# Optimization experiments

Measured on AMD Instinct MI355X. Metric: run time of the kernel, lower is better.

The kernel has to match this reference:

```python
"""Two-layer hybrid streaming-encoder trunk with parallel head groups (Hymba-style).

Each layer is a single mixer sub-layer with DeepNorm post-normalisation and adaLN
conditioning:
    shift, scale, gate = Linear(silu(c))
    h  = x * (1 + scale) + shift
    p  = h @ W_in                       (one combined projection, columns split among groups)
    yA = PoolMix(a) * silu(gA)          multi-scale trailing-mean pooling, 4 channel groups
    yB = u * (W_s LN(v) + b) * silu(gB) chunked spatial gating, 4 heads, 128-position blocks
    yC = StickBreak(q, k, v) * silu(gC) stick-breaking attention, 8 heads
    x  = LayerNorm(alpha * x + gate * concat(yA, yB, yC) @ W_out)
Inputs:  x (BATCH, SEQ, D_MODEL), c (BATCH, D_MODEL), per-layer weights stacked on DEPTH.
Output:  (BATCH, SEQ, D_MODEL).
"""
import jax, jax.numpy as jnp
from jax import lax
import numpy as np

D_MODEL = 1024
BATCH = 32
SEQ = 2048
DEPTH = 2

CHUNK = 64
HEAD_DIM = 64
POOL_WIDTH = D_MODEL // 4
POOL_WINDOWS = (2, 4, 8, 16)
POOL_GROUPS = len(POOL_WINDOWS)
POOL_GROUP_DIM = POOL_WIDTH // POOL_GROUPS
SGU_WIDTH = D_MODEL // 4
SGU_HEADS = SGU_WIDTH // HEAD_DIM
SGU_BLOCK = 2 * CHUNK
SB_WIDTH = D_MODEL - POOL_WIDTH - SGU_WIDTH
SB_HEADS = SB_WIDTH // HEAD_DIM
ATTN_BLOCK = 2 * CHUNK
IN_WIDTHS = (POOL_WIDTH, POOL_WIDTH,
             SGU_WIDTH, SGU_WIDTH, SGU_WIDTH,
             SB_WIDTH, SB_WIDTH, SB_WIDTH, SB_WIDTH)
IN_WIDTH = sum(IN_WIDTHS)
DN_ALPHA = (2 * DEPTH) ** 0.25
DN_BETA = (8 * DEPTH) ** -0.25
LN_EPS = 1e-5


def _layer_norm(x, g, b):
    xf = x.astype(jnp.float32)
    mu = jnp.mean(xf, axis=-1, keepdims=True)
    var = jnp.mean(jnp.square(xf - mu), axis=-1, keepdims=True)
    y = (xf - mu) * lax.rsqrt(var + LN_EPS)
    return (y * g.astype(jnp.float32) + b.astype(jnp.float32)).astype(x.dtype)


def _pool_mixer(a, w, scale):
    """a: (B,S,POOL_WIDTH). Trailing mean over window w_g minus the token, per-group linear, per-channel scale."""
    B, S, _ = a.shape
    af = a.astype(jnp.float32)
    cs = jnp.cumsum(af, axis=1)
    pos = jnp.arange(S)
    means = []
    for g, win in enumerate(POOL_WINDOWS):
        csg = cs[..., g * POOL_GROUP_DIM:(g + 1) * POOL_GROUP_DIM]
        lag = jnp.pad(csg, ((0, 0), (win, 0), (0, 0)))[:, :S]
        cnt = jnp.minimum(pos + 1, win).astype(jnp.float32)[None, :, None]
        means.append((csg - lag) / cnt)
    mean = jnp.stack(means, axis=2)
    d = (mean - af.reshape(B, S, POOL_GROUPS, POOL_GROUP_DIM)).astype(a.dtype)
    y = jnp.einsum('bsgc,gcd->bsgd', d, w).reshape(B, S, POOL_WIDTH)
    return y * scale


def _spatial_gating(u, v, ln_g, ln_b, w_s, b_s):
    """u, v: (B,S,SGU_WIDTH). u * (W_s LN(v) + b) inside 128-position blocks, chunk-causal mask."""
    B, S, _ = u.shape
    v = _layer_norm(v, ln_g, ln_b)
    t = jnp.arange(SGU_BLOCK)
    mask = (t[None, :] // CHUNK) <= (t[:, None] // CHUNK)
    w = jnp.where(mask[None], w_s, 0.0)
    vb = v.reshape(B, S // SGU_BLOCK, SGU_BLOCK, SGU_HEADS, HEAD_DIM)
    mixed = jnp.einsum('hts,bnshd->bnthd', w, vb) + b_s.T[None, None, :, :, None]
    return u * mixed.reshape(B, S, SGU_WIDTH)


def _stick_breaking(q, k, v):
    """q,k,v: (B,S,SB_WIDTH). A[t,s] = beta[t,s] * prod_{s<j<t}(1-beta[t,j]), s<t, no softmax."""
    B, S, _ = q.shape
    q = q.reshape(B, S, SB_HEADS, HEAD_DIM).transpose(0, 2, 1, 3)
    k = k.reshape(B, S, SB_HEADS, HEAD_DIM).transpose(0, 2, 1, 3)
    v = v.reshape(B, S, SB_HEADS, HEAD_DIM).transpose(0, 2, 1, 3)
    inv_sqrt_d = HEAD_DIM ** -0.5
    outs = []
    for i in range(S // ATTN_BLOCK):
        start = i * ATTN_BLOCK
        end = start + ATTN_BLOCK
        qb = q[:, :, start:end]
        kb = k[:, :, :end]
        vb = v[:, :, :end]
        z = jnp.einsum('bhtd,bhsd->bhts', qb, kb).astype(jnp.float32) * inv_sqrt_d
        tpos = start + jnp.arange(ATTN_BLOCK)
        spos = jnp.arange(end)
        mask = spos[None, :] < tpos[:, None]
        log_beta = jax.nn.log_sigmoid(z)
        log_1m_beta = jnp.where(mask, log_beta - z, 0.0)
        later = lax.cumsum(log_1m_beta, axis=3, reverse=True) - log_1m_beta
        a = jnp.where(mask, jnp.exp(log_beta + later), 0.0)
        outs.append(jnp.einsum('bhts,bhsd->bhtd', a.astype(v.dtype), vb))
    o = jnp.concatenate(outs, axis=2)
    return o.transpose(0, 2, 1, 3).reshape(B, S, SB_WIDTH)


def setup_inputs(seed: int = 0) -> dict:
    key = jax.random.key(seed)
    ks = jax.random.split(key, 16)
    f32 = jnp.float32
    nrm = lambda k, shape, s: jax.random.normal(k, shape, f32) * s
    x = jax.random.normal(ks[0], (BATCH, SEQ, D_MODEL), f32)
    c = jax.random.normal(ks[1], (BATCH, D_MODEL), f32)
    w_in = nrm(ks[2], (DEPTH, D_MODEL, IN_WIDTH), D_MODEL ** -0.5)
    pool_w = nrm(ks[3], (DEPTH, POOL_GROUPS, POOL_GROUP_DIM, POOL_GROUP_DIM), POOL_GROUP_DIM ** -0.5)
    pool_scale = 1.0 + nrm(ks[4], (DEPTH, POOL_WIDTH), 0.05)
    sgu_ln_g = 1.0 + nrm(ks[5], (DEPTH, SGU_WIDTH), 0.02)
    sgu_ln_b = nrm(ks[6], (DEPTH, SGU_WIDTH), 0.02)
    sgu_w = nrm(ks[7], (DEPTH, SGU_HEADS, SGU_BLOCK, SGU_BLOCK), SGU_BLOCK ** -0.5)
    sgu_b = 1.0 + nrm(ks[8], (DEPTH, SGU_HEADS, SGU_BLOCK), 0.02)
    w_out = nrm(ks[9], (DEPTH, D_MODEL, D_MODEL), DN_BETA * D_MODEL ** -0.5)
    ada_w = nrm(ks[10], (DEPTH, D_MODEL, 3 * D_MODEL), D_MODEL ** -0.5)
    ada_b = nrm(ks[11], (DEPTH, 3 * D_MODEL), 0.02)
    ln_g = 1.0 + nrm(ks[12], (DEPTH, D_MODEL), 0.02)
    ln_b = nrm(ks[13], (DEPTH, D_MODEL), 0.02)
    return {"x": x, "c": c, "w_in": w_in, "pool_w": pool_w, "pool_scale": pool_scale,
            "sgu_ln_g": sgu_ln_g, "sgu_ln_b": sgu_ln_b, "sgu_w": sgu_w, "sgu_b": sgu_b,
            "w_out": w_out, "ada_w": ada_w, "ada_b": ada_b, "ln_g": ln_g, "ln_b": ln_b}


def reference(x, c, w_in, pool_w, pool_scale, sgu_ln_g, sgu_ln_b, sgu_w, sgu_b,
              w_out, ada_w, ada_b, ln_g, ln_b):
    splits = list(np.cumsum(IN_WIDTHS)[:-1])
    for l in range(DEPTH):
        mod = jax.nn.silu(c) @ ada_w[l] + ada_b[l]
        shift, scale, gate = jnp.split(mod, 3, axis=-1)
        h = x * (1.0 + scale[:, None, :]) + shift[:, None, :]
        p = h @ w_in[l]
        a, g_a, u, v_sg, g_b, q, k, v_sb, g_c = jnp.split(p, splits, axis=-1)
        y_a = _pool_mixer(a, pool_w[l], pool_scale[l]) * jax.nn.silu(g_a)
        y_b = _spatial_gating(u, v_sg, sgu_ln_g[l], sgu_ln_b[l], sgu_w[l], sgu_b[l]) * jax.nn.silu(g_b)
        y_c = _stick_breaking(q, k, v_sb) * jax.nn.silu(g_c)
        y = jnp.concatenate([y_a, y_b, y_c], axis=-1) @ w_out[l]
        x = _layer_norm(DN_ALPHA * x + gate[:, None, :] * y, ln_g[l], ln_b[l])
    return x
```

## Files before the change

kernel.hip:

```cpp
#include <hip/hip_runtime.h>
#include <hip/hip_cooperative_groups.h>
#include <cstdio>
#include <cstdint>
namespace cg = cooperative_groups;
__device__ __forceinline__ int launder_v(int x) { asm volatile("" : "+v"(x)); return x; }
__device__ __forceinline__ int launder_s(int x) { asm volatile("" : "+s"(x)); return x; }
namespace pg8 {
#define PG8_LAS __attribute__((address_space(3)))
typedef unsigned short bf16_t;
typedef short bf16x8 __attribute__((ext_vector_type(8)));
typedef float f32x4 __attribute__((ext_vector_type(4)));
typedef unsigned u32x4 __attribute__((ext_vector_type(4)));
constexpr int BM = 256, BK = 64, HALF = 128, HTB = HALF * BK * 2  , STAGE_BYTES = 8 * HTB, NXCD = 8, WGM = 8;

__host__ __device__ __forceinline__ int lds_byte(int r, int c) { const int st = (r >> 4) * 2 + (c >> 5), rr = r & 15, cc = c & 31, ob = rr * 64 + cc * 2; return st * 1024 + (ob ^ (((ob >> 9) & 1) << 5)); }
__host__ __device__ __forceinline__ void stage_rc(int b, int& R, int& C) { const int st = b / 1024, sb = b % 1024, swz = sb ^ (((sb >> 9) & 1) << 5); R = (st >> 1) * 16 + swz / 64; C = (st & 1) * 32 + (swz % 64) / 2; }
__host__ __device__ __forceinline__ int perm32(int rho) { const int n = rho >> 4, i = rho & 15; return 8 * (i >> 2) + 4 * n + (i & 3); }

struct Unit { int pm, pn; };
struct Gemm { const bf16_t* A; const bf16_t* Bt; int M, N, K; };

struct StaticOrder {
    int nM, nN, nwg, G, c;
    __host__ __device__ void init(int M, int N, int G_, int c_) { nM = M / BM; nN = N / BM; nwg = nM * nN; G = G_; c = c_; }
// ... 110 lines not shown
                    for (int n = 0; n < 2; ++n) acc[a][b][m][n] = (f32x4){0.f, 0.f, 0.f, 0.f};
        cur = nxt; cA = nA; cB = nB; ++ui;
        if constexpr (ALIGN_EPI) { if (wr == 1) PG8_BAR; }
    }
    PG8_WAIT_V(0);
    if constexpr (!ALIGN_EPI) { if (wr == 0) PG8_BAR; }
    PG8_BAR;
    if constexpr (Epi::AFTER_DRAIN) { E.fused(acc, cur, wr, wc, fr, fq, lds, wid, lane); S.done(cur); }
#undef PG8_SA
#undef PG8_SB
#undef PG8_STAGE
#undef PG8_LDA
#undef PG8_LDB
#undef PG8_MMA
#undef PG8_WAIT_V
#undef PG8_WAIT_L
#undef PG8_BAR
#undef PG8_SCHED
}
}

#define DI __device__ __forceinline__
#define LAS __attribute__((address_space(3)))
typedef unsigned short bf16_t;
typedef short bf16x8 __attribute__((ext_vector_type(8)));
typedef float f32x4 __attribute__((ext_vector_type(4)));
typedef float f32x16 __attribute__((ext_vector_type(16)));
typedef unsigned u32x4 __attribute__((ext_vector_type(4)));
typedef unsigned u32x2 __attribute__((ext_vector_type(2)));
typedef __bf16 bf16x2_t __attribute__((ext_vector_type(2)));
typedef float f32x2_t __attribute__((ext_vector_type(2)));

constexpr int D = 1024, BATCH = 32, SEQ = 2048, MTOK = BATCH * SEQ, NIN = 3328, DEPTH = 2;
constexpr int C_A = 0, C_GA = 256, C_U = 512, C_VS = 768, C_GB = 1024, C_Q = 1280, C_K = 1792, C_V = 2304, C_GC = 2816;
constexpr float DN_ALPHA = 1.41421356237309515f;
constexpr float LN_EPS = 1e-5f;
constexpr float LOG2E = 1.44269504088896341f;

constexpr size_t WS_WIN = 0;
constexpr size_t WS_WOUT = WS_WIN + (size_t)DEPTH * NIN * D * 2;
constexpr size_t WS_MOD = WS_WOUT + (size_t)DEPTH * D * D * 2;
constexpr size_t WS_HB = WS_MOD + (size_t)DEPTH * BATCH * 3 * D * 4;
constexpr size_t WS_P = WS_HB + (size_t)MTOK * D * 2;
constexpr size_t WS_Y = WS_P + (size_t)MTOK * NIN * 2;
constexpr size_t WS_R0 = WS_Y + (size_t)MTOK * D * 2;
constexpr size_t WS_R1 = WS_R0 + (size_t)MTOK * D * 2;
constexpr size_t WS_PSTAT = WS_R1 + (size_t)MTOK * D * 2;
constexpr size_t WS_RSTAT = WS_PSTAT + (size_t)MTOK * 16 * 2 * 4;
constexpr size_t WS_SGW = WS_RSTAT + (size_t)MTOK * 2 * 4;
constexpr size_t WS_END = WS_SGW + (size_t)DEPTH * 4 * 128 * 128 * 2;

constexpr int LDS_BYTES = 139264;
constexpr int NTHREADS = 512, NWAVES = 8;
#ifndef DUP
#define DUP 0
#endif

struct Params {
    const float *x, *c, *w_in, *pool_w, *pool_scale, *sgu_ln_g, *sgu_ln_b, *sgu_w, *sgu_b, *w_out, *ada_w, *ada_b, *ln_g, *ln_b;
    float* out; unsigned char* ws;
    int ph_lo, ph_hi;
};

DI unsigned pk2(float lo, float hi) { f32x2_t v = {lo, hi}; bf16x2_t b = __builtin_convertvector(v, bf16x2_t); return __builtin_bit_cast(unsigned, b); }
DI float bf2f(unsigned short u) { return __builtin_bit_cast(float, (unsigned)u << 16); }
DI float bflo(unsigned u) { return __builtin_bit_cast(float, u << 16); }
DI float bfhi(unsigned u) { return __builtin_bit_cast(float, u & 0xffff0000u); }
DI float silu_f(float v) { return v * __builtin_amdgcn_rcpf(1.f + __builtin_amdgcn_exp2f(-v * LOG2E)); }
DI float wave_sum(float v) {
#pragma unroll
    for (int o = 1; o < 64; o <<= 1) v += __shfl_xor(v, o);
    return v;
}
DI float swap32(float v, int hh) {
    const unsigned u = __builtin_bit_cast(unsigned, v);
    const auto rr = __builtin_amdgcn_permlane32_swap(u, u, false, false);
    return __builtin_bit_cast(float, hh ? rr[0] : rr[1]);
}
DI int crow(int i, int hh) { return (i & 3) + 8 * (i >> 2) + 4 * hh; }
#define MFMA32(a, b, c) __builtin_amdgcn_mfma_f32_32x32x16_bf16((a), (b), (c), 0, 0, 0)
#define LDS_WAIT() asm volatile("s_waitcnt lgkmcnt(0)" ::: "memory")

struct EpiP {
    static constexpr bool PERM = true, AFTER_DRAIN = false;
    bf16_t* O;
    DI void operator()(const pg8::f32x4 (&acc)[2][2][4][2], const pg8::Unit& u, int wr, int wc, int fr, int fq) const {
        const int row0 = u.pm * 256 + wr * 64 + fr, col0 = u.pn * 256 + wc * 32 + 8 * fq;
#pragma unroll
        for (int ai = 0; ai < 2; ++ai)
#pragma unroll
            for (int m = 0; m < 4; ++m) {
                bf16_t* rowp = O + (size_t)(row0 + ai * 128 + m * 16) * NIN + col0;
#pragma unroll
                for (int bj = 0; bj < 2; ++bj) {
                    const pg8::f32x4 v0 = acc[ai][bj][m][0], v1 = acc[ai][bj][m][1];
                    u32x4 w; w.x = pk2(v0[0], v0[1]); w.y = pk2(v0[2], v0[3]); w.z = pk2(v1[0], v1[1]); w.w = pk2(v1[2], v1[3]);
                    *(u32x4*)(rowp + bj * 128) = w;
                }
            }
    }
};
struct EpiRes {
    static constexpr bool PERM = true, AFTER_DRAIN = false;
    const float* xsrc;
    const bf16_t* rsrc;
    const float* rstat;
    const float* lng; const float* lnb;
    const float* gate;
    bf16_t* R; float* pstat;
    DI void operator()(const pg8::f32x4 (&acc)[2][2][4][2], const pg8::Unit& u, int wr, int wc, int fr, int fq) const {
        const int row0 = u.pm * 256 + wr * 64 + fr, col0 = u.pn * 256 + wc * 32 + 8 * fq;
        const int b = (u.pm * 256) >> 11;
        f32x4 ga[2][2];
#pragma unroll
        for (int bj = 0; bj < 2; ++bj)
#pragma unroll
            for (int n = 0; n < 2; ++n) ga[bj][n] = *(const f32x4*)(gate + (size_t)b * 3072 + col0 + bj * 128 + 4 * n);
#pragma unroll
        for (int ai = 0; ai < 2; ++ai)
#pragma unroll
            for (int m = 0; m < 4; ++m) {
                const int row = row0 + ai * 128 + m * 16;
                float mean = 0.f, rstd = 1.f;
                if (rsrc) { const f32x2_t st = *(const f32x2_t*)(rstat + (size_t)row * 2); mean = st.x; rstd = st.y; }
                float s = 0.f, ss = 0.f;
#pragma unroll
                for (int bj = 0; bj < 2; ++bj) {
                    const int col = col0 + bj * 128;
                    f32x4 x0, x1;
                    if (rsrc) {
// ... 137 lines not shown
                const int col = 8 * lane + 512 * j + 4 * q;
                f32x4 g = {1.f, 1.f, 1.f, 1.f}, bb = {0.f, 0.f, 0.f, 0.f}, sh = bb, scl = bb;
                if (MODE != 0) { g = *(const f32x4*)(lg + col); bb = *(const f32x4*)(lb + col); }
                if (MODE != 2) { sh = *(const f32x4*)(mod + (size_t)b * 3072 + col); scl = *(const f32x4*)(mod + (size_t)b * 3072 + 1024 + col); }
#pragma unroll
                for (int u = 0; u < RU; ++u) {
                    f32x4 w = v[u][j][q];
                    if (MODE != 0) w = (w - mean[u]) * rstd[u] * g + bb;
                    if (MODE == 2) *(f32x4*)(P.out + (size_t)(row0 + u) * D + col) = w;
                    else v[u][j][q] = w * (scl + 1.f) + sh;
                }
            }
        if (MODE != 2) {
#pragma unroll
            for (int u = 0; u < RU; ++u)
#pragma unroll
                for (int j = 0; j < 2; ++j) {
                    const f32x4 a = v[u][j][0], c = v[u][j][1];
                    u32x4 o; o.x = pk2(a[0], a[1]); o.y = pk2(a[2], a[3]); o.z = pk2(c[0], c[1]); o.w = pk2(c[2], c[3]);
                    *(u32x4*)(hb + (size_t)(row0 + u) * D + 8 * lane + 512 * j) = o;
                }
        }
    }
}

constexpr int VT_PITCH = 272;
constexpr int SG_OST = 36;
DI int vt_off(int ch) { return ch * VT_PITCH + (ch >> 6) * 32; }
DI void sgu_unit(const Params& P, int l, int unit, LAS unsigned char* lds, int tid, int lane, int wave) {
    const bf16_t* p = (const bf16_t*)(P.ws + WS_P); bf16_t* Y = (bf16_t*)(P.ws + WS_Y);
    const int tok0 = unit * 128;
    {
        const int s = tid >> 2, qd = tid & 3;
        const bf16_t* vp = p + (size_t)(tok0 + s) * NIN + C_VS + qd * 64;
        u32x4 raw[8];
#pragma unroll
        for (int c = 0; c < 8; ++c) raw[c] = *(const u32x4*)(vp + 8 * c);
        float sm = 0.f, sq = 0.f;
#pragma unroll
        for (int c = 0; c < 8; ++c) {
            const float a0 = bflo(raw[c].x), a1 = bfhi(raw[c].x), a2 = bflo(raw[c].y), a3 = bfhi(raw[c].y), a4 = bflo(raw[c].z), a5 = bfhi(raw[c].z), a6 = bflo(raw[c].w), a7 = bfhi(raw[c].w);
            sm += ((a0 + a1) + (a2 + a3)) + ((a4 + a5) + (a6 + a7));
            sq += ((a0 * a0 + a1 * a1) + (a2 * a2 + a3 * a3)) + ((a4 * a4 + a5 * a5) + (a6 * a6 + a7 * a7));
        }
        sm += __shfl_xor(sm, 1); sq += __shfl_xor(sq, 1);
        sm += __shfl_xor(sm, 2); sq += __shfl_xor(sq, 2);
        const float mean = sm * (1.f / 256.f);
        const float var = fmaxf(sq * (1.f / 256.f) - mean * mean, 0.f);
        const float rstd = 1.f / sqrtf(var + LN_EPS);
        const float* gp = P.sgu_ln_g + l * 256 + qd * 64; const float* bp = P.sgu_ln_b + l * 256 + qd * 64;
        LAS bf16_t* vt = (LAS bf16_t*)(lds + vt_off(qd * 64) + s * 2);
#pragma unroll
        for (int c = 0; c < 8; ++c) {
            const f32x4 g0 = *(const f32x4*)(gp + 8 * c), g1 = *(const f32x4*)(gp + 8 * c + 4), b0 = *(const f32x4*)(bp + 8 * c), b1 = *(const f32x4*)(bp + 8 * c + 4);
            const float a[8] = {bflo(raw[c].x), bfhi(raw[c].x), bflo(raw[c].y), bfhi(raw[c].y), bflo(raw[c].z), bfhi(raw[c].z), bflo(raw[c].w), bfhi(raw[c].w)};
#pragma unroll
            for (int e = 0; e < 8; ++e) {
                const float gg = e < 4 ? g0[e & 3] : g1[e & 3], bb = e < 4 ? b0[e & 3] : b1[e & 3];
                vt[(8 * c + e) * (VT_PITCH / 2)] = (bf16_t)(pk2((a[e] - mean) * rstd * gg + bb, 0.f) & 0xffffu);
            }
        }
    }
    const int h = wave & 3, dblk = wave >> 2, r = lane & 31, hh = lane >> 5;
    const int ch = h * 64 + 32 * dblk + r;
    const bf16_t* wb = (const bf16_t*)(P.ws + WS_SGW) + ((size_t)(l * 4 + h) * 128 + r) * 128 + 8 * hh;
    bf16x8 af[24];
#pragma unroll
    for (int ks = 0; ks < 4; ++ks)
#pragma unroll
        for (int tb = 0; tb < 4; ++tb) af[ks * 4 + tb] = *(const bf16x8*)(wb + (size_t)(32 * tb) * 128 + 16 * ks);
#pragma unroll
    for (int ks = 4; ks < 8; ++ks)
#pragma unroll
        for (int tb = 2; tb < 4; ++tb) af[16 + (ks - 4) * 2 + (tb - 2)] = *(const bf16x8*)(wb + (size_t)(32 * tb) * 128 + 16 * ks);
    __syncthreads();
    f32x16 acc[4];
#pragma unroll
    for (int tb = 0; tb < 4; ++tb)
#pragma unroll
        for (int i = 0; i < 16; ++i) acc[tb][i] = 0.f;
#pragma unroll
    for (int ks = 0; ks < 8; ++ks) {
        const bf16x8 bfrag = *(const LAS bf16x8*)(lds + vt_off(ch) + (16 * ks + 8 * hh) * 2);
#pragma unroll
        for (int tb = (ks < 4 ? 0 : 2); tb < 4; ++tb)
            acc[tb] = MFMA32(ks < 4 ? af[ks * 4 + tb] : af[16 + (ks - 4) * 2 + (tb - 2)], bfrag, acc[tb]);
    }
    const int erow = lane >> 2, edc = lane & 3;
    const size_t ecol = (size_t)h * 64 + 32 * dblk + edc * 8;
    u32x4 uu[8], gg[8];
#pragma unroll
    for (int k = 0; k < 8; ++k) {
        const size_t tok = (size_t)(tok0 + erow + 16 * k);
        uu[k] = *(const u32x4*)(p + tok * NIN + C_U + ecol); gg[k] = *(const u32x4*)(p + tok * NIN + C_GB + ecol);
    }
    __syncthreads();
    LAS float* ost = (LAS float*)(lds + wave * (64 * SG_OST * 4));
    const float* sb = P.sgu_b + (l * 4 + h) * 128;
#pragma unroll
    for (int half = 0; half < 2; ++half) {
#pragma unroll
        for (int tb2 = 0; tb2 < 2; ++tb2)
#pragma unroll
            for (int i = 0; i < 16; ++i) ost[(32 * tb2 + crow(i, hh)) * SG_OST + r] = acc[2 * half + tb2][i];
#pragma unroll
        for (int it = 0; it < 4; ++it) {
            const int k = 4 * half + it, t = erow + 16 * k;
            const LAS float* op = ost + (erow + 16 * it) * SG_OST + edc * 8;
            const f32x4 a = *(const LAS f32x4*)op, b = *(const LAS f32x4*)(op + 4);
            const float bias = sb[t];
            const u32x4 u = uu[k], g = gg[k];
            u32x4 w;
            w.x = pk2(bflo(u.x) * (a[0] + bias) * silu_f(bflo(g.x)), bfhi(u.x) * (a[1] + bias) * silu_f(bfhi(g.x)));
            w.y = pk2(bflo(u.y) * (a[2] + bias) * silu_f(bflo(g.y)), bfhi(u.y) * (a[3] + bias) * silu_f(bfhi(g.y)));
            w.z = pk2(bflo(u.z) * (b[0] + bias) * silu_f(bflo(g.z)), bfhi(u.z) * (b[1] + bias) * silu_f(bfhi(g.z)));
            w.w = pk2(bflo(u.w) * (b[2] + bias) * silu_f(bflo(g.w)), bfhi(u.w) * (b[3] + bias) * silu_f(bfhi(g.w)));
            *(u32x4*)(Y + (size_t)(tok0 + t) * D + 256 + ecol) = w;
        }
    }
    __syncthreads();
}

typedef short v4i16_t __attribute__((ext_vector_type(4)));
DI v4i16_t lds_tr16(const LAS unsigned char* p) { return __builtin_amdgcn_ds_read_tr16_b64_v4i16((LAS v4i16_t*)p); }
constexpr int OST_PITCH = 68;
DI void tile_epilogue(const f32x16& o0, const f32x16& o1, LAS float* ost, int lane, const bf16_t* grow  , bf16_t* yrow, const float* colscale) {
    const int r = lane & 31, hh = lane >> 5;
#pragma unroll
    for (int i = 0; i < 16; ++i) { ost[crow(i, hh) * OST_PITCH + r] = o0[i]; ost[crow(i, hh) * OST_PITCH + 32 + r] = o1[i]; }
#pragma unroll
    for (int it = 0; it < 4; ++it) {
        const int c = lane + 64 * it, q = c >> 3, dc = c & 7;
        const u32x4 g = *(const u32x4*)(grow + (size_t)q * NIN + dc * 8);
        const f32x4 a = *(const LAS f32x4*)(ost + q * OST_PITCH + dc * 8), b = *(const LAS f32x4*)(ost + q * OST_PITCH + dc * 8 + 4);
        f32x4 s0 = {1.f, 1.f, 1.f, 1.f}, s1 = s0;
        if (colscale) { s0 = *(const f32x4*)(colscale + dc * 8); s1 = *(const f32x4*)(colscale + dc * 8 + 4); }
        u32x4 w;
        w.x = pk2(a[0] * s0[0] * silu_f(bflo(g.x)), a[1] * s0[1] * silu_f(bfhi(g.x)));
        w.y = pk2(a[2] * s0[2] * silu_f(bflo(g.y)), a[3] * s0[3] * silu_f(bfhi(g.y)));
        w.z = pk2(b[0] * s1[0] * silu_f(bflo(g.z)), b[1] * s1[1] * silu_f(bfhi(g.z)));
        w.w = pk2(b[2] * s1[2] * silu_f(bflo(g.w)), b[3] * s1[3] * silu_f(bfhi(g.w)));
        *(u32x4*)(yrow + (size_t)q * D + dc * 8) = w;
    }
}

constexpr int PA_PITCH = 144;
DI void pool_wave(const Params& P, int l, int gw, int NGW, int lane, LAS unsigned char* wl) {
    const bf16_t* p = (const bf16_t*)(P.ws + WS_P); bf16_t* Y = (bf16_t*)(P.ws + WS_Y);
    const int g = gw & 3, r = lane & 31, hh = lane >> 5;
    const int win = 2 << g;
    LAS float* ost = (LAS float*)(wl + 7168);
    bf16x8 bw[4][2];
#pragma unroll
    for (int s = 0; s < 4; ++s)
#pragma unroll
        for (int db = 0; db < 2; ++db) {
            const float* wp = P.pool_w + ((size_t)(l * 4 + g) * 64 + 16 * s + 8 * hh) * 64 + 32 * db + r;
            u32x4 a; a.x = pk2(wp[0], wp[64]); a.y = pk2(wp[128], wp[192]); a.z = pk2(wp[256], wp[320]); a.w = pk2(wp[384], wp[448]);
            bw[s][db] = __builtin_bit_cast(bf16x8, a);
        }
    for (int tile = gw >> 2; tile < MTOK / 32; tile += NGW >> 2) {
        const int tok0 = tile * 32, pos0 = tok0 & (SEQ - 1), pos = pos0 + r;
#pragma unroll
        for (int it = 0; it < 6; ++it) {
            const int c = lane + 64 * it, row = c >> 3, dc = c & 7;
            u32x4 v = {0u, 0u, 0u, 0u};
            if (row >= 16 || pos0 != 0) v = *(const u32x4*)(p + (size_t)(tok0 - 16 + row) * NIN + C_A + g * 64 + dc * 8);
            *(LAS u32x4*)(wl + row * PA_PITCH + dc * 16) = v;
        }
        const int cnt = (pos + 1 < win) ? pos + 1 : win;
        const float inv = 1.f / (float)cnt;
        f32x16 acc0, acc1;
#pragma unroll
        for (int i = 0; i < 16; ++i) { acc0[i] = 0.f; acc1[i] = 0.f; }
#pragma unroll
        for (int s = 0; s < 4; ++s) {
            const LAS unsigned char* base = wl + (16 + r) * PA_PITCH + (16 * s + 8 * hh) * 2;
            const u32x4 own = *(const LAS u32x4*)base;
            float sum[8];
            sum[0] = bflo(own.x); sum[1] = bfhi(own.x); sum[2] = bflo(own.y); sum[3] = bfhi(own.y); sum[4] = bflo(own.z); sum[5] = bfhi(own.z); sum[6] = bflo(own.w); sum[7] = bfhi(own.w);
            for (int j = 1; j < win; ++j) {
                const u32x4 v = *(const LAS u32x4*)(base - j * PA_PITCH);
                sum[0] += bflo(v.x); sum[1] += bfhi(v.x); sum[2] += bflo(v.y); sum[3] += bfhi(v.y); sum[4] += bflo(v.z); sum[5] += bfhi(v.z); sum[6] += bflo(v.w); sum[7] += bfhi(v.w);
            }
            u32x4 a;
            a.x = pk2(sum[0] * inv - bflo(own.x), sum[1] * inv - bfhi(own.x)); a.y = pk2(sum[2] * inv - bflo(own.y), sum[3] * inv - bfhi(own.y));
            a.z = pk2(sum[4] * inv - bflo(own.z), sum[5] * inv - bfhi(own.z)); a.w = pk2(sum[6] * inv - bflo(own.w), sum[7] * inv - bfhi(own.w));
            const bf16x8 af = __builtin_bit_cast(bf16x8, a);
            acc0 = MFMA32(af, bw[s][0], acc0);
            acc1 = MFMA32(af, bw[s][1], acc1);
        }
        tile_epilogue(acc0, acc1, ost, lane, p + (size_t)tok0 * NIN + C_GA + g * 64, Y + (size_t)tok0 * D + g * 64, P.pool_scale + l * 256 + g * 64);
    }
}

constexpr int KT_PITCH = 144;
constexpr int VT_OFF = 32 * KT_PITCH;
DI void attn_unit(const Params& P, int unit, int lane, LAS unsigned char* wl) {
    const bf16_t* p = (const bf16_t*)(P.ws + WS_P); bf16_t* Y = (bf16_t*)(P.ws + WS_Y);
    const int qt = unit & 63, h = (unit >> 6) & 7, b = unit >> 9;
    const int r = lane & 31, hh = lane >> 5;
    const size_t tokb = (size_t)b * SEQ;
    LAS float* ost = (LAS float*)wl;
    const size_t rowoff = (tokb + (lane >> 3)) * NIN + h * 64 + (lane & 7) * 8;
    const bf16_t* qp0 = p + rowoff + C_Q; const bf16_t* kp0 = p + rowoff + C_K; const bf16_t* vp0 = p + rowoff + C_V; const bf16_t* gp0 = p + rowoff + C_GC;
    const int klds = (lane >> 3) * KT_PITCH + (lane & 7) * 16;
    const int vlds = VT_OFF + ((lane & 7) >> 2) * 2048 + (lane >> 3) * 64 + (lane & 3) * 16;
    const int frd = r * KT_PITCH + hh * 16;
    const int trbase = VT_OFF + (4 * hh + ((lane & 15) >> 2)) * 64 + ((lane >> 4) & 1) * 32 + (lane & 3) * 8;
    bf16x8 qf[4]; u32x4 gt[4], kn[4], vn[4];
    {
        const size_t o = (size_t)qt * 32 * NIN;
        u32x4 qv[4];
#pragma unroll
        for (int it = 0; it < 4; ++it) qv[it] = *(const u32x4*)(qp0 + o + (size_t)it * 8 * NIN);
#pragma unroll
        for (int it = 0; it < 4; ++it) kn[it] = *(const u32x4*)(kp0 + o + (size_t)it * 8 * NIN);
#pragma unroll
        for (int it = 0; it < 4; ++it) vn[it] = *(const u32x4*)(vp0 + o + (size_t)it * 8 * NIN);
#pragma unroll
        for (int it = 0; it < 4; ++it) gt[it] = *(const u32x4*)(gp0 + o + (size_t)it * 8 * NIN);
#pragma unroll
        for (int it = 0; it < 4; ++it) *(LAS u32x4*)(wl + klds + it * 8 * KT_PITCH) = qv[it];
#pragma unroll
        for (int s = 0; s < 4; ++s) qf[s] = *(const LAS bf16x8*)(wl + frd + s * 32);
    }
    f32x16 o0, o1;
#pragma unroll
    for (int i = 0; i < 16; ++i) { o0[i] = 0.f; o1[i] = 0.f; }
    float carry = 0.f;
    const float CZ = 0.125f * LOG2E;
    for (int kb = qt; kb >= 0; --kb) {
#pragma unroll
        for (int it = 0; it < 4; ++it) *(LAS u32x4*)(wl + klds + it * 8 * KT_PITCH) = kn[it];
#pragma unroll
        for (int it = 0; it < 4; ++it) *(LAS u32x4*)(wl + vlds + it * 512) = vn[it];
        if (kb > 0) {
            const size_t o = (size_t)(kb - 1) * 32 * NIN;
#pragma unroll
            for (int it = 0; it < 4; ++it) kn[it] = *(const u32x4*)(kp0 + o + (size_t)it * 8 * NIN);
#pragma unroll
            for (int it = 0; it < 4; ++it) vn[it] = *(const u32x4*)(vp0 + o + (size_t)it * 8 * NIN);
        }
        f32x16 z;
#pragma unroll
        for (int i = 0; i < 16; ++i) z[i] = 0.f;
#pragma unroll
        for (int s = 0; s < 4; ++s) { const bf16x8 kf = *(const LAS bf16x8*)(wl + frd + s * 32); z = MFMA32(kf, qf[s], z); }
        float l1m[16], lbv[16];
#pragma unroll
        for (int i = 0; i < 16; ++i) {
            const float t = z[i] * CZ;
            const float e = __builtin_amdgcn_exp2f(-fabsf(t));
            const float sp = fmaxf(t, 0.f) + __builtin_amdgcn_logf(1.f + e);
            l1m[i] = -sp; lbv[i] = t - sp;
        }
        if (kb == qt) {
#pragma unroll
            for (int i = 0; i < 16; ++i) if (crow(i, hh) >= r) { l1m[i] = 0.f; lbv[i] = -__builtin_inff(); }
        }
        float gs[4], og[4];
#pragma unroll
        for (int q = 0; q < 4; ++q) { gs[q] = (l1m[4 * q] + l1m[4 * q + 1]) + (l1m[4 * q + 2] + l1m[4 * q + 3]); og[q] = swap32(gs[q], hh); }
        float suf = carry;
        float a[16];
#pragma unroll
        for (int q = 3; q >= 0; --q) {
            float lat = suf + (hh == 0 ? og[q] : 0.f);
            a[4 * q + 3] = __builtin_amdgcn_exp2f(lbv[4 * q + 3] + lat); lat += l1m[4 * q + 3];
            a[4 * q + 2] = __builtin_amdgcn_exp2f(lbv[4 * q + 2] + lat); lat += l1m[4 * q + 2];
            a[4 * q + 1] = __builtin_amdgcn_exp2f(lbv[4 * q + 1] + lat); lat += l1m[4 * q + 1];
            a[4 * q] = __builtin_amdgcn_exp2f(lbv[4 * q] + lat);
            suf += gs[q] + og[q];
        }
        carry = suf;
        u32x4 pa0, pa1;
        pa0.x = pk2(a[0], a[1]); pa0.y = pk2(a[2], a[3]); pa0.z = pk2(a[4], a[5]); pa0.w = pk2(a[6], a[7]);
        pa1.x = pk2(a[8], a[9]); pa1.y = pk2(a[10], a[11]); pa1.z = pk2(a[12], a[13]); pa1.w = pk2(a[14], a[15]);
        bf16x8 vf[2][2];
#pragma unroll
        for (int s = 0; s < 2; ++s)
#pragma unroll
            for (int db = 0; db < 2; ++db) {
                const v4i16_t lo = lds_tr16(wl + trbase + db * 2048 + (16 * s) * 64), hi = lds_tr16(wl + trbase + db * 2048 + (16 * s + 8) * 64);
                vf[s][db] = __builtin_shufflevector(lo, hi, 0, 1, 2, 3, 4, 5, 6, 7);
            }
        o0 = MFMA32(__builtin_bit_cast(bf16x8, pa0), vf[0][0], o0);
        o0 = MFMA32(__builtin_bit_cast(bf16x8, pa1), vf[1][0], o0);
        o1 = MFMA32(__builtin_bit_cast(bf16x8, pa0), vf[0][1], o1);
        o1 = MFMA32(__builtin_bit_cast(bf16x8, pa1), vf[1][1], o1);
        if (__ballot(carry > -160.f) == 0ull) break;
    }
#pragma unroll
    for (int i = 0; i < 16; ++i) { ost[crow(i, hh) * OST_PITCH + r] = o0[i]; ost[crow(i, hh) * OST_PITCH + 32 + r] = o1[i]; }
    bf16_t* yp0 = Y + (tokb + qt * 32 + (lane >> 3)) * D + 512 + h * 64 + (lane & 7) * 8;
#pragma unroll
    for (int it = 0; it < 4; ++it) {
        const LAS float* op = ost + ((lane >> 3) + 8 * it) * OST_PITCH + (lane & 7) * 8;
        const f32x4 a = *(const LAS f32x4*)op, bq = *(const LAS f32x4*)(op + 4);
        const u32x4 g = gt[it];
        u32x4 w;
        w.x = pk2(a[0] * silu_f(bflo(g.x)), a[1] * silu_f(bfhi(g.x)));
        w.y = pk2(a[2] * silu_f(bflo(g.y)), a[3] * silu_f(bfhi(g.y)));
        w.z = pk2(bq[0] * silu_f(bflo(g.z)), bq[1] * silu_f(bfhi(g.z)));
        w.w = pk2(bq[2] * silu_f(bflo(g.w)), bq[3] * silu_f(bfhi(g.w)));
        *(u32x4*)(yp0 + (size_t)it * 8 * D) = w;
    }
}

DI void mixers(const Params& P, int l, LAS unsigned char* lds, int lane, int wave) {
    lane = launder_v(lane); wave = launder_s(wave);
    const int gw = blockIdx.x * NWAVES + wave, NGW = gridDim.x * NWAVES;
#ifndef MXMASK
#define MXMASK 7
#endif
    for (int rep = 0; rep < ((DUP & 4) ? 2 : 1); ++rep)
    if (MXMASK & 1) for (int unit = blockIdx.x; unit < BATCH * 16; unit += gridDim.x) sgu_unit(P, l, unit, lds, launder_v(threadIdx.x), lane, wave);
    for (int rep = 0; rep < ((DUP & 8) ? 2 : 1); ++rep)
    if (MXMASK & 2) pool_wave(P, l, gw, NGW, lane, lds + wave * 16384);
    for (int rep = 0; rep < ((DUP & 16) ? 2 : 1); ++rep)
    if (MXMASK & 4) for (int unit = gw; unit < BATCH * 8 * 64; unit += NGW) attn_unit(P, unit, lane, lds + wave * 16384);
}

__global__ void __launch_bounds__(NTHREADS, 2) fwd_mega(Params P) {
    extern __shared__ __attribute__((aligned(16))) unsigned char lds_raw[];
    LAS unsigned char* lds = (LAS unsigned char*)lds_raw;
    cg::grid_group grid = cg::this_grid();
    const int tid = threadIdx.x, lane = tid & 63, wave = __builtin_amdgcn_readfirstlane(tid >> 6);
    const int lo = P.ph_lo, hi = P.ph_hi;
#ifndef PHMASK
#define PHMASK 0x3ff
#endif
#define IN(k) (((PHMASK >> (k)) & 1) && lo <= (k) && (k) < hi)
#define SEAM(k) do { if (IN(k) && IN((k) + 1)) grid.sync(); } while (0)
    bf16_t* hb = (bf16_t*)(P.ws + WS_HB); bf16_t* pbuf = (bf16_t*)(P.ws + WS_P); bf16_t* ybuf = (bf16_t*)(P.ws + WS_Y);
    const bf16_t* win_t = (const bf16_t*)(P.ws + WS_WIN); const bf16_t* wout_t = (const bf16_t*)(P.ws + WS_WOUT);
    const float* mod = (const float*)(P.ws + WS_MOD);

    if (IN(0)) for (int rep = 0; rep < ((DUP & 64) ? 2 : 1); ++rep) phase0(P, lds, tid, lane, wave);
    SEAM(0);
    if (IN(1)) for (int rep = 0; rep < ((DUP & 32) ? 2 : 1); ++rep) row_pass<0>(P, lane, wave);
    SEAM(1);
#pragma unroll 1
    for (int l = 0; l < DEPTH; ++l) {
        const int pb = 2 + 4 * l;
        if (IN(pb)) for (int rep = 0; rep < ((DUP & 1) ? 2 : 1); ++rep) {
            pg8::Gemm g{hb, win_t + (size_t)l * NIN * D, MTOK, NIN, D}; pg8::StaticOrder S; S.init(MTOK, NIN, (int)gridDim.x, (int)blockIdx.x);
            EpiP E{pbuf};
            pg8::gemm_phase<EpiP, pg8::StaticOrder, true, true>(lds, g, S, E);
        }
        SEAM(pb);
        if (IN(pb + 1)) mixers(P, l, lds, lane, wave);
        SEAM(pb + 1);
        if (IN(pb + 2)) for (int rep = 0; rep < ((DUP & 2) ? 2 : 1); ++rep) {
            pg8::Gemm g{ybuf, wout_t + (size_t)l * D * D, MTOK, D, D}; pg8::StaticOrder S; S.init(MTOK, D, (int)gridDim.x, (int)blockIdx.x);
            EpiRes E{P.x, l == 0 ? nullptr : (const bf16_t*)(P.ws + WS_R0), (const float*)(P.ws + WS_RSTAT), P.ln_g, P.ln_b,
                     mod + (size_t)l * BATCH * 3072 + 2048, (bf16_t*)(P.ws + (l == 0 ? WS_R0 : WS_R1)), (float*)(P.ws + WS_PSTAT)};
            pg8::gemm_phase<EpiRes, pg8::StaticOrder, true, true>(lds, g, S, E);
        }
        SEAM(pb + 2);
        if (IN(pb + 3)) { if (l == 0) { for (int rep = 0; rep < ((DUP & 32) ? 2 : 1); ++rep) row_pass<1>(P, lane, wave); } else row_pass<2>(P, lane, wave); }
        SEAM(pb + 3);
    }
#undef IN
#undef SEAM
}

#ifndef N_LAUNCH_PER_PHASE
#define N_LAUNCH_PER_PHASE 0
#endif
extern "C" void kernel_launch(void* const* d_in, const int* in_sizes, int n_in, void* d_out, int out_size, void* d_ws, size_t ws_size, hipStream_t stream) {
    static int grid = 0;
    if (grid == 0) {
        if (n_in != 14 || out_size != MTOK * D || ws_size < WS_END) { fprintf(stderr, "kernel_launch: unexpected shapes (n_in %d out %d ws %zu need %zu)\n", n_in, out_size, ws_size, (size_t)WS_END); grid = -1; return; }
        int dev = 0, cus = 0, per_cu = 0;
        hipGetDevice(&dev);
        hipDeviceGetAttribute(&cus, hipDeviceAttributeMultiprocessorCount, dev);
        if (hipFuncSetAttribute((const void*)fwd_mega, hipFuncAttributeMaxDynamicSharedMemorySize, LDS_BYTES) != hipSuccess) { fprintf(stderr, "kernel_launch: hipFuncSetAttribute failed\n"); grid = -1; return; }
        if (hipOccupancyMaxActiveBlocksPerMultiprocessor(&per_cu, (const void*)fwd_mega, NTHREADS, LDS_BYTES) != hipSuccess || per_cu < 1) { fprintf(stderr, "kernel_launch: occupancy query says %d\n", per_cu); per_cu = 1; }
        (void)hipGetLastError();
        grid = cus * 1;
// ... 21 lines not shown
```

Before: 2.331 ms.

## Write Q/K/V to head-contiguous buffers and persist attention waves with prefetch

The input-projection GEMM epilogue now routes the Q, K and V column tiles into separate per-(batch, head) contiguous buffers instead of the wide strided P matrix. P shrinks to the remaining columns. The attention mixer becomes a persistent per-wave loop that prefetches the next unit's Q/K/V during the current epilogue. With a 256-block grid it also uses an XCD-aware unit mapping so waves sharing a head land together for cache reuse. The aim is coalesced, cache-friendly K/V streaming in the causal loop, at the cost of more epilogue addressing logic and extra register pressure from prefetching.

```diff
diff --git a/kernel.hip b/kernel.hip
--- a/kernel.hip
+++ b/kernel.hip
@@ -166,7 +166,10 @@
 typedef float f32x2_t __attribute__((ext_vector_type(2)));
 
 constexpr int D = 1024, BATCH = 32, SEQ = 2048, MTOK = BATCH * SEQ, NIN = 3328, DEPTH = 2;
-constexpr int C_A = 0, C_GA = 256, C_U = 512, C_VS = 768, C_GB = 1024, C_Q = 1280, C_K = 1792, C_V = 2304, C_GC = 2816;
+constexpr int NP = 1792;
+constexpr int C_A = 0, C_GA = 256, C_U = 512, C_VS = 768, C_GB = 1024, C_GC = 1280;
+constexpr size_t QKV_PAIR = (size_t)SEQ * 64;
+constexpr size_t QKV_ONE = (size_t)BATCH * 8 * QKV_PAIR;
 constexpr float DN_ALPHA = 1.41421356237309515f;
 constexpr float LN_EPS = 1e-5f;
 constexpr float LOG2E = 1.44269504088896341f;
@@ -176,7 +179,8 @@
 constexpr size_t WS_MOD = WS_WOUT + (size_t)DEPTH * D * D * 2;
 constexpr size_t WS_HB = WS_MOD + (size_t)DEPTH * BATCH * 3 * D * 4;
 constexpr size_t WS_P = WS_HB + (size_t)MTOK * D * 2;
-constexpr size_t WS_Y = WS_P + (size_t)MTOK * NIN * 2;
+constexpr size_t WS_QKV = WS_P + (size_t)MTOK * NP * 2;
+constexpr size_t WS_Y = WS_QKV + 3 * QKV_ONE * 2;
 constexpr size_t WS_R0 = WS_Y + (size_t)MTOK * D * 2;
 constexpr size_t WS_R1 = WS_R0 + (size_t)MTOK * D * 2;
 constexpr size_t WS_PSTAT = WS_R1 + (size_t)MTOK * D * 2;
@@ -217,19 +221,29 @@
 
 struct EpiP {
     static constexpr bool PERM = true, AFTER_DRAIN = false;
-    bf16_t* O;
+    bf16_t* O; bf16_t* QKV;
     DI void operator()(const pg8::f32x4 (&acc)[2][2][4][2], const pg8::Unit& u, int wr, int wc, int fr, int fq) const {
-        const int row0 = u.pm * 256 + wr * 64 + fr, col0 = u.pn * 256 + wc * 32 + 8 * fq;
+        const int row0 = u.pm * 256 + wr * 64 + fr;
+        const bool qkv = (u.pn >= 5 && u.pn < 11);
+        bf16_t* base; size_t rstride; int bjstride;
+        if (qkv) {
+            const int which = (u.pn - 5) >> 1, b = (u.pm * 256) >> 11, s0 = (u.pm * 256) & (SEQ - 1);
+            base = QKV + (size_t)which * QKV_ONE + ((size_t)b * 8 + ((u.pn - 5) & 1) * 4 + (wc >> 1)) * QKV_PAIR + (size_t)(s0 + wr * 64 + fr) * 64 + (wc & 1) * 32 + 8 * fq;
+            rstride = 64; bjstride = 2 * (int)QKV_PAIR;
+        } else {
+            const int pcol = (u.pn < 5 ? u.pn * 256 : u.pn * 256 - 1536) + wc * 32 + 8 * fq;
+            base = O + (size_t)row0 * NP + pcol; rstride = NP; bjstride = 128;
+        }
 #pragma unroll
         for (int ai = 0; ai < 2; ++ai)
 #pragma unroll
             for (int m = 0; m < 4; ++m) {
-                bf16_t* rowp = O + (size_t)(row0 + ai * 128 + m * 16) * NIN + col0;
+                bf16_t* rowp = base + (size_t)(ai * 128 + m * 16) * rstride;
 #pragma unroll
                 for (int bj = 0; bj < 2; ++bj) {
                     const pg8::f32x4 v0 = acc[ai][bj][m][0], v1 = acc[ai][bj][m][1];
                     u32x4 w; w.x = pk2(v0[0], v0[1]); w.y = pk2(v0[2], v0[3]); w.z = pk2(v1[0], v1[1]); w.w = pk2(v1[2], v1[3]);
-                    *(u32x4*)(rowp + bj * 128) = w;
+                    *(u32x4*)(rowp + (size_t)bj * bjstride) = w;
                 }
             }
     }
@@ -433,7 +447,7 @@
     const int tok0 = unit * 128;
     {
         const int s = tid >> 2, qd = tid & 3;
-        const bf16_t* vp = p + (size_t)(tok0 + s) * NIN + C_VS + qd * 64;
+        const bf16_t* vp = p + (size_t)(tok0 + s) * NP + C_VS + qd * 64;
         u32x4 raw[8];
 #pragma unroll
         for (int c = 0; c < 8; ++c) raw[c] = *(const u32x4*)(vp + 8 * c);
@@ -493,7 +507,7 @@
 #pragma unroll
     for (int k = 0; k < 8; ++k) {
         const size_t tok = (size_t)(tok0 + erow + 16 * k);
-        uu[k] = *(const u32x4*)(p + tok * NIN + C_U + ecol); gg[k] = *(const u32x4*)(p + tok * NIN + C_GB + ecol);
+        uu[k] = *(const u32x4*)(p + tok * NP + C_U + ecol); gg[k] = *(const u32x4*)(p + tok * NP + C_GB + ecol);
     }
     __syncthreads();
     LAS float* ost = (LAS float*)(lds + wave * (64 * SG_OST * 4));
@@ -532,7 +546,7 @@
 #pragma unroll
     for (int it = 0; it < 4; ++it) {
         const int c = lane + 64 * it, q = c >> 3, dc = c & 7;
-        const u32x4 g = *(const u32x4*)(grow + (size_t)q * NIN + dc * 8);
+        const u32x4 g = *(const u32x4*)(grow + (size_t)q * NP + dc * 8);
         const f32x4 a = *(const LAS f32x4*)(ost + q * OST_PITCH + dc * 8), b = *(const LAS f32x4*)(ost + q * OST_PITCH + dc * 8 + 4);
         f32x4 s0 = {1.f, 1.f, 1.f, 1.f}, s1 = s0;
         if (colscale) { s0 = *(const f32x4*)(colscale + dc * 8); s1 = *(const f32x4*)(colscale + dc * 8 + 4); }
@@ -566,7 +580,7 @@
         for (int it = 0; it < 6; ++it) {
             const int c = lane + 64 * it, row = c >> 3, dc = c & 7;
             u32x4 v = {0u, 0u, 0u, 0u};
-            if (row >= 16 || pos0 != 0) v = *(const u32x4*)(p + (size_t)(tok0 - 16 + row) * NIN + C_A + g * 64 + dc * 8);
+            if (row >= 16 || pos0 != 0) v = *(const u32x4*)(p + (size_t)(tok0 - 16 + row) * NP + C_A + g * 64 + dc * 8);
             *(LAS u32x4*)(wl + row * PA_PITCH + dc * 16) = v;
         }
         const int cnt = (pos + 1 < win) ? pos + 1 : win;
@@ -591,121 +605,152 @@
             acc0 = MFMA32(af, bw[s][0], acc0);
             acc1 = MFMA32(af, bw[s][1], acc1);
         }
-        tile_epilogue(acc0, acc1, ost, lane, p + (size_t)tok0 * NIN + C_GA + g * 64, Y + (size_t)tok0 * D + g * 64, P.pool_scale + l * 256 + g * 64);
+        tile_epilogue(acc0, acc1, ost, lane, p + (size_t)tok0 * NP + C_GA + g * 64, Y + (size_t)tok0 * D + g * 64, P.pool_scale + l * 256 + g * 64);
     }
 }
 
 constexpr int KT_PITCH = 144;
 constexpr int VT_OFF = 32 * KT_PITCH;
-DI void attn_unit(const Params& P, int unit, int lane, LAS unsigned char* wl) {
+DI void attn_wave(const Params& P, int gw, int NGW, int lane, LAS unsigned char* wl) {
     const bf16_t* p = (const bf16_t*)(P.ws + WS_P); bf16_t* Y = (bf16_t*)(P.ws + WS_Y);
-    const int qt = unit & 63, h = (unit >> 6) & 7, b = unit >> 9;
+    constexpr int NU = BATCH * 8 * 64;
     const int r = lane & 31, hh = lane >> 5;
-    const size_t tokb = (size_t)b * SEQ;
     LAS float* ost = (LAS float*)wl;
-    const size_t rowoff = (tokb + (lane >> 3)) * NIN + h * 64 + (lane & 7) * 8;
-    const bf16_t* qp0 = p + rowoff + C_Q; const bf16_t* kp0 = p + rowoff + C_K; const bf16_t* vp0 = p + rowoff + C_V; const bf16_t* gp0 = p + rowoff + C_GC;
     const int klds = (lane >> 3) * KT_PITCH + (lane & 7) * 16;
     const int vlds = VT_OFF + ((lane & 7) >> 2) * 2048 + (lane >> 3) * 64 + (lane & 3) * 16;
     const int frd = r * KT_PITCH + hh * 16;
     const int trbase = VT_OFF + (4 * hh + ((lane & 15) >> 2)) * 64 + ((lane >> 4) & 1) * 32 + (lane & 3) * 8;
-    bf16x8 qf[4]; u32x4 gt[4], kn[4], vn[4];
+    const float CZ = 0.125f * LOG2E;
+    const bool xmap = (gridDim.x == 256);
+    const int xlw = (int)(blockIdx.x >> 3) * 8 + (gw & 7), xbase = (int)(blockIdx.x & 7) * 32 + (xlw >> 6);
+    int round = 0;
+    int unit = xmap ? ((xbase << 6) | (xlw & 63)) : gw;
+    if (unit >= NU) return;
+    const bf16_t* qb = (const bf16_t*)(P.ws + WS_QKV); const bf16_t* kbuf = qb + QKV_ONE; const bf16_t* vbuf = qb + 2 * QKV_ONE;
+    size_t pairoff = (size_t)(unit >> 6) * QKV_PAIR + (size_t)lane * 8;
+    size_t goff = ((size_t)(unit >> 9) * SEQ + (lane >> 3)) * NP + C_GC + ((unit >> 6) & 7) * 64 + (lane & 7) * 8;
+    u32x4 qv[4], gt[4], kn[4], vn[4];
     {
-        const size_t o = (size_t)qt * 32 * NIN;
-        u32x4 qv[4];
-#pragma unroll
-        for (int it = 0; it < 4; ++it) qv[it] = *(const u32x4*)(qp0 + o + (size_t)it * 8 * NIN);
-#pragma unroll
-        for (int it = 0; it < 4; ++it) kn[it] = *(const u32x4*)(kp0 + o + (size_t)it * 8 * NIN);
-#pragma unroll
-        for (int it = 0; it < 4; ++it) vn[it] = *(const u32x4*)(vp0 + o + (size_t)it * 8 * NIN);
-#pragma unroll
-        for (int it = 0; it < 4; ++it) gt[it] = *(const u32x4*)(gp0 + o + (size_t)it * 8 * NIN);
+        const size_t o = pairoff + (size_t)(unit & 63) * 2048;
+#pragma unroll
+        for (int it = 0; it < 4; ++it) qv[it] = *(const u32x4*)(qb + o + it * 512);
+#pragma unroll
+        for (int it = 0; it < 4; ++it) kn[it] = *(const u32x4*)(kbuf + o + it * 512);
+#pragma unroll
+        for (int it = 0; it < 4; ++it) vn[it] = *(const u32x4*)(vbuf + o + it * 512);
+#pragma unroll
+        for (int it = 0; it < 4; ++it) gt[it] = *(const u32x4*)(p + goff + (size_t)((unit & 63) * 32 + it * 8) * NP);
+    }
+    for (;;) {
+        const int qt = unit & 63, h = (unit >> 6) & 7, b = unit >> 9;
+        const size_t tokb = (size_t)b * SEQ;
+        const bf16_t* kp0 = kbuf + pairoff; const bf16_t* vp0 = vbuf + pairoff;
+        bf16x8 qf[4];
 #pragma unroll
         for (int it = 0; it < 4; ++it) *(LAS u32x4*)(wl + klds + it * 8 * KT_PITCH) = qv[it];
 #pragma unroll
         for (int s = 0; s < 4; ++s) qf[s] = *(const LAS bf16x8*)(wl + frd + s * 32);
-    }
-    f32x16 o0, o1;
-#pragma unroll
-    for (int i = 0; i < 16; ++i) { o0[i] = 0.f; o1[i] = 0.f; }
-    float carry = 0.f;
-    const float CZ = 0.125f * LOG2E;
-    for (int kb = qt; kb >= 0; --kb) {
-#pragma unroll
-        for (int it = 0; it < 4; ++it) *(LAS u32x4*)(wl + klds + it * 8 * KT_PITCH) = kn[it];
-#pragma unroll
-        for (int it = 0; it < 4; ++it) *(LAS u32x4*)(wl + vlds + it * 512) = vn[it];
-        if (kb > 0) {
-            const size_t o = (size_t)(kb - 1) * 32 * NIN;
-#pragma unroll
-            for (int it = 0; it < 4; ++it) kn[it] = *(const u32x4*)(kp0 + o + (size_t)it * 8 * NIN);
-#pragma unroll
-            for (int it = 0; it < 4; ++it) vn[it] = *(const u32x4*)(vp0 + o + (size_t)it * 8 * NIN);
-        }
-        f32x16 z;
-#pragma unroll
-        for (int i = 0; i < 16; ++i) z[i] = 0.f;
-#pragma unroll
-        for (int s = 0; s < 4; ++s) { const bf16x8 kf = *(const LAS bf16x8*)(wl + frd + s * 32); z = MFMA32(kf, qf[s], z); }
-        float l1m[16], lbv[16];
-#pragma unroll
-        for (int i = 0; i < 16; ++i) {
-            const float t = z[i] * CZ;
-            const float e = __builtin_amdgcn_exp2f(-fabsf(t));
-            const float sp = fmaxf(t, 0.f) + __builtin_amdgcn_logf(1.f + e);
-            l1m[i] = -sp; lbv[i] = t - sp;
-        }
-        if (kb == qt) {
-#pragma unroll
-            for (int i = 0; i < 16; ++i) if (crow(i, hh) >= r) { l1m[i] = 0.f; lbv[i] = -__builtin_inff(); }
-        }
-        float gs[4], og[4];
-#pragma unroll
-        for (int q = 0; q < 4; ++q) { gs[q] = (l1m[4 * q] + l1m[4 * q + 1]) + (l1m[4 * q + 2] + l1m[4 * q + 3]); og[q] = swap32(gs[q], hh); }
-        float suf = carry;
-        float a[16];
-#pragma unroll
-        for (int q = 3; q >= 0; --q) {
-            float lat = suf + (hh == 0 ? og[q] : 0.f);
-            a[4 * q + 3] = __builtin_amdgcn_exp2f(lbv[4 * q + 3] + lat); lat += l1m[4 * q + 3];
-            a[4 * q + 2] = __builtin_amdgcn_exp2f(lbv[4 * q + 2] + lat); lat += l1m[4 * q + 2];
-            a[4 * q + 1] = __builtin_amdgcn_exp2f(lbv[4 * q + 1] + lat); lat += l1m[4 * q + 1];
-            a[4 * q] = __builtin_amdgcn_exp2f(lbv[4 * q] + lat);
-            suf += gs[q] + og[q];
-        }
-        carry = suf;
-        u32x4 pa0, pa1;
-        pa0.x = pk2(a[0], a[1]); pa0.y = pk2(a[2], a[3]); pa0.z = pk2(a[4], a[5]); pa0.w = pk2(a[6], a[7]);
-        pa1.x = pk2(a[8], a[9]); pa1.y = pk2(a[10], a[11]); pa1.z = pk2(a[12], a[13]); pa1.w = pk2(a[14], a[15]);
-        bf16x8 vf[2][2];
-#pragma unroll
-        for (int s = 0; s < 2; ++s)
-#pragma unroll
-            for (int db = 0; db < 2; ++db) {
-                const v4i16_t lo = lds_tr16(wl + trbase + db * 2048 + (16 * s) * 64), hi = lds_tr16(wl + trbase + db * 2048 + (16 * s + 8) * 64);
-                vf[s][db] = __builtin_shufflevector(lo, hi, 0, 1, 2, 3, 4, 5, 6, 7);
-            }
-        o0 = MFMA32(__builtin_bit_cast(bf16x8, pa0), vf[0][0], o0);
-        o0 = MFMA32(__builtin_bit_cast(bf16x8, pa1), vf[1][0], o0);
-        o1 = MFMA32(__builtin_bit_cast(bf16x8, pa0), vf[0][1], o1);
-        o1 = MFMA32(__builtin_bit_cast(bf16x8, pa1), vf[1][1], o1);
-        if (__ballot(carry > -160.f) == 0ull) break;
-    }
-#pragma unroll
-    for (int i = 0; i < 16; ++i) { ost[crow(i, hh) * OST_PITCH + r] = o0[i]; ost[crow(i, hh) * OST_PITCH + 32 + r] = o1[i]; }
-    bf16_t* yp0 = Y + (tokb + qt * 32 + (lane >> 3)) * D + 512 + h * 64 + (lane & 7) * 8;
-#pragma unroll
-    for (int it = 0; it < 4; ++it) {
-        const LAS float* op = ost + ((lane >> 3) + 8 * it) * OST_PITCH + (lane & 7) * 8;
-        const f32x4 a = *(const LAS f32x4*)op, bq = *(const LAS f32x4*)(op + 4);
-        const u32x4 g = gt[it];
-        u32x4 w;
-        w.x = pk2(a[0] * silu_f(bflo(g.x)), a[1] * silu_f(bfhi(g.x)));
-        w.y = pk2(a[2] * silu_f(bflo(g.y)), a[3] * silu_f(bfhi(g.y)));
-        w.z = pk2(bq[0] * silu_f(bflo(g.z)), bq[1] * silu_f(bfhi(g.z)));
-        w.w = pk2(bq[2] * silu_f(bflo(g.w)), bq[3] * silu_f(bfhi(g.w)));
-        *(u32x4*)(yp0 + (size_t)it * 8 * D) = w;
+        f32x16 o0, o1;
+#pragma unroll
+        for (int i = 0; i < 16; ++i) { o0[i] = 0.f; o1[i] = 0.f; }
+        float carry = 0.f;
+        for (int kb = qt; kb >= 0; --kb) {
+#pragma unroll
+            for (int it = 0; it < 4; ++it) *(LAS u32x4*)(wl + klds + it * 8 * KT_PITCH) = kn[it];
+#pragma unroll
+            for (int it = 0; it < 4; ++it) *(LAS u32x4*)(wl + vlds + it * 512) = vn[it];
+            if (kb > 0) {
+                const size_t o = (size_t)(kb - 1) * 2048;
+#pragma unroll
+                for (int it = 0; it < 4; ++it) kn[it] = *(const u32x4*)(kp0 + o + it * 512);
+#pragma unroll
+                for (int it = 0; it < 4; ++it) vn[it] = *(const u32x4*)(vp0 + o + it * 512);
+            }
+            f32x16 z;
+#pragma unroll
+            for (int i = 0; i < 16; ++i) z[i] = 0.f;
+#pragma unroll
+            for (int s = 0; s < 4; ++s) { const bf16x8 kf = *(const LAS bf16x8*)(wl + frd + s * 32); z = MFMA32(kf, qf[s], z); }
+            float l1m[16], lbv[16];
+#pragma unroll
+            for (int i = 0; i < 16; ++i) {
+                const float t = z[i] * CZ;
+                const float e = __builtin_amdgcn_exp2f(-fabsf(t));
+                const float sp = fmaxf(t, 0.f) + __builtin_amdgcn_logf(1.f + e);
+                l1m[i] = -sp; lbv[i] = t - sp;
+            }
+            if (kb == qt) {
+#pragma unroll
+                for (int i = 0; i < 16; ++i) if (crow(i, hh) >= r) { l1m[i] = 0.f; lbv[i] = -__builtin_inff(); }
+            }
+            float gs[4], og[4];
+#pragma unroll
+            for (int q = 0; q < 4; ++q) { gs[q] = (l1m[4 * q] + l1m[4 * q + 1]) + (l1m[4 * q + 2] + l1m[4 * q + 3]); og[q] = swap32(gs[q], hh); }
+            float suf = carry;
+            float a[16];
+#pragma unroll
+            for (int q = 3; q >= 0; --q) {
+                float lat = suf + (hh == 0 ? og[q] : 0.f);
+                a[4 * q + 3] = __builtin_amdgcn_exp2f(lbv[4 * q + 3] + lat); lat += l1m[4 * q + 3];
+                a[4 * q + 2] = __builtin_amdgcn_exp2f(lbv[4 * q + 2] + lat); lat += l1m[4 * q + 2];
+                a[4 * q + 1] = __builtin_amdgcn_exp2f(lbv[4 * q + 1] + lat); lat += l1m[4 * q + 1];
+                a[4 * q] = __builtin_amdgcn_exp2f(lbv[4 * q] + lat);
+                suf += gs[q] + og[q];
+            }
+            carry = suf;
+            u32x4 pa0, pa1;
+            pa0.x = pk2(a[0], a[1]); pa0.y = pk2(a[2], a[3]); pa0.z = pk2(a[4], a[5]); pa0.w = pk2(a[6], a[7]);
+            pa1.x = pk2(a[8], a[9]); pa1.y = pk2(a[10], a[11]); pa1.z = pk2(a[12], a[13]); pa1.w = pk2(a[14], a[15]);
+            bf16x8 vf[2][2];
+#pragma unroll
+            for (int s = 0; s < 2; ++s)
+#pragma unroll
+                for (int db = 0; db < 2; ++db) {
+                    const v4i16_t lo = lds_tr16(wl + trbase + db * 2048 + (16 * s) * 64), hi = lds_tr16(wl + trbase + db * 2048 + (16 * s + 8) * 64);
+                    vf[s][db] = __builtin_shufflevector(lo, hi, 0, 1, 2, 3, 4, 5, 6, 7);
+                }
+            o0 = MFMA32(__builtin_bit_cast(bf16x8, pa0), vf[0][0], o0);
+            o0 = MFMA32(__builtin_bit_cast(bf16x8, pa1), vf[1][0], o0);
+            o1 = MFMA32(__builtin_bit_cast(bf16x8, pa0), vf[0][1], o1);
+            o1 = MFMA32(__builtin_bit_cast(bf16x8, pa1), vf[1][1], o1);
+            if (__ballot(carry > -160.f) == 0ull) break;
+        }
+        ++round;
+        const int nxt = xmap ? (((xbase + 4 * round) << 6) | (xlw & 63)) : unit + NGW;
+        const bool has_next = xmap ? (round < 8) : (nxt < NU);
+        size_t pairoff_n = pairoff, goff_n = goff;
+        if (has_next) {
+            pairoff_n = (size_t)(nxt >> 6) * QKV_PAIR + (size_t)lane * 8;
+            goff_n = ((size_t)(nxt >> 9) * SEQ + (lane >> 3)) * NP + C_GC + ((nxt >> 6) & 7) * 64 + (lane & 7) * 8;
+            const size_t o = pairoff_n + (size_t)(nxt & 63) * 2048;
+#pragma unroll
+            for (int it = 0; it < 4; ++it) qv[it] = *(const u32x4*)(qb + o + it * 512);
+#pragma unroll
+            for (int it = 0; it < 4; ++it) kn[it] = *(const u32x4*)(kbuf + o + it * 512);
+#pragma unroll
+            for (int it = 0; it < 4; ++it) vn[it] = *(const u32x4*)(vbuf + o + it * 512);
+        }
+#pragma unroll
+        for (int i = 0; i < 16; ++i) { ost[crow(i, hh) * OST_PITCH + r] = o0[i]; ost[crow(i, hh) * OST_PITCH + 32 + r] = o1[i]; }
+        bf16_t* yp0 = Y + (tokb + qt * 32 + (lane >> 3)) * D + 512 + h * 64 + (lane & 7) * 8;
+#pragma unroll
+        for (int it = 0; it < 4; ++it) {
+            const LAS float* op = ost + ((lane >> 3) + 8 * it) * OST_PITCH + (lane & 7) * 8;
+            const f32x4 a = *(const LAS f32x4*)op, bq = *(const LAS f32x4*)(op + 4);
+            const u32x4 g = gt[it];
+            u32x4 w;
+            w.x = pk2(a[0] * silu_f(bflo(g.x)), a[1] * silu_f(bfhi(g.x)));
+            w.y = pk2(a[2] * silu_f(bflo(g.y)), a[3] * silu_f(bfhi(g.y)));
+            w.z = pk2(bq[0] * silu_f(bflo(g.z)), bq[1] * silu_f(bfhi(g.z)));
+            w.w = pk2(bq[2] * silu_f(bflo(g.w)), bq[3] * silu_f(bfhi(g.w)));
+            *(u32x4*)(yp0 + (size_t)it * 8 * D) = w;
+        }
+        if (!has_next) break;
+        {
+#pragma unroll
+            for (int it = 0; it < 4; ++it) gt[it] = *(const u32x4*)(p + goff_n + (size_t)((nxt & 63) * 32 + it * 8) * NP);
+        }
+        unit = nxt; pairoff = pairoff_n; goff = goff_n;
     }
 }
 
@@ -720,7 +765,7 @@
     for (int rep = 0; rep < ((DUP & 8) ? 2 : 1); ++rep)
     if (MXMASK & 2) pool_wave(P, l, gw, NGW, lane, lds + wave * 16384);
     for (int rep = 0; rep < ((DUP & 16) ? 2 : 1); ++rep)
-    if (MXMASK & 4) for (int unit = gw; unit < BATCH * 8 * 64; unit += NGW) attn_unit(P, unit, lane, lds + wave * 16384);
+    if (MXMASK & 4) attn_wave(P, gw, NGW, lane, lds + wave * 16384);
 }
 
 __global__ void __launch_bounds__(NTHREADS, 2) fwd_mega(Params P) {
@@ -747,7 +792,7 @@
         const int pb = 2 + 4 * l;
         if (IN(pb)) for (int rep = 0; rep < ((DUP & 1) ? 2 : 1); ++rep) {
             pg8::Gemm g{hb, win_t + (size_t)l * NIN * D, MTOK, NIN, D}; pg8::StaticOrder S; S.init(MTOK, NIN, (int)gridDim.x, (int)blockIdx.x);
-            EpiP E{pbuf};
+            EpiP E{pbuf, (bf16_t*)(P.ws + WS_QKV)};
             pg8::gemm_phase<EpiP, pg8::StaticOrder, true, true>(lds, g, S, E);
         }
         SEAM(pb);
```

Measured after the change: 2.305 ms. No clear change (-1.1%).
